# Kernel optimization log

Measured on AMD Instinct MI355X. Metric: run time of the kernel, lower is better.

The kernel has to match this reference:

```python
"""Two-layer hybrid decoder trunk (causal).

Even layers: one combined input projection whose columns are split between
  (A) stick-breaking attention, 8 heads x 64 (no softmax, no positions, strictly causal)
  (B) multi-scale causal pooling, 4 channel groups x 128 (windows 2/4/8/16)
  outputs concatenated -> one output projection.
Odd layers: (C) S5-style block-diagonal complex linear state-space layer
  (64 groups of 16 channels, 64 complex states per group) + GELU + GLU.
Every layer then cross-attends (4 heads) into 256 memory tokens and applies a
gated MLP with a width-3 causal depthwise convolution after the up-projection.
Pre-RMSNorm before every sub-layer, plain residual adds, final RMSNorm.

Inputs:  x (BATCH, SEQ, D_MODEL), mem (BATCH, 256, D_MODEL), parameters.
Output:  (BATCH, SEQ, D_MODEL).
"""
import math
import jax
import jax.numpy as jnp
from jax import lax

D_MODEL = 1024
BATCH = 16
SEQ = 2048
DEPTH = 2

N_EVEN = (DEPTH + 1) // 2
N_ODD = DEPTH // 2
SB_HEADS = 8
SB_HEAD_DIM = 64
SB_WIDTH = SB_HEADS * SB_HEAD_DIM
QUERY_BLOCK = 128
POOL_WINDOWS = (2, 4, 8, 16)
POOL_WIDTH = D_MODEL - SB_WIDTH
POOL_GROUP = POOL_WIDTH // len(POOL_WINDOWS)
AB_IN_WIDTH = 3 * SB_WIDTH + POOL_WIDTH
SSM_WIDTH = D_MODEL
SSM_GROUP = 16
SSM_GROUPS = SSM_WIDTH // SSM_GROUP
SSM_STATE = 64
DT_MIN = 1e-3
DT_MAX = 1e-1
MEM_LEN = 256
XA_HEADS = 4
XA_HEAD_DIM = D_MODEL // XA_HEADS
D_FF = 2816
CONV_WIDTH = 3
EPS = 1e-6


def rmsnorm(x, g):
    xf = x.astype(jnp.float32)
    xf = xf * lax.rsqrt(jnp.mean(xf * xf, axis=-1, keepdims=True) + EPS)
    return (xf * g.astype(jnp.float32)).astype(x.dtype)


def stick_breaking_attention(q, k, v):
    """q, k, v: (B, S, H, dh) -> (B, S, H, dh).
    A[t,s] = beta[t,s] * prod_{s<j<t} (1 - beta[t,j]), beta = sigmoid(q.k/sqrt(dh)), s < t."""
    seq = q.shape[1]
    scale = q.shape[-1] ** -0.5
    outs = []
    for t0 in range(0, seq, QUERY_BLOCK):
        t1 = t0 + QUERY_BLOCK
        z = jnp.einsum('bqhd,bkhd->bhqk', q[:, t0:t1], k[:, :t1]).astype(jnp.float32) * scale
        causal = jnp.arange(t1)[None, :] < (t0 + jnp.arange(QUERY_BLOCK))[:, None]
        log_beta = jax.nn.log_sigmoid(z)
        log_keep = jnp.where(causal, log_beta - z, 0.0)
        after = lax.cumsum(log_keep, axis=3, reverse=True) - log_keep
        w = jnp.where(causal, jnp.exp(log_beta + after), 0.0)
        outs.append(jnp.einsum('bhqk,bkhd->bqhd', w.astype(v.dtype), v[:, :t1]))
    return jnp.concatenate(outs, axis=1)


def multiscale_pool(u, w_grp, scale):
    """u: (B, S, POOL_WIDTH). Group g: trailing-window mean over POOL_WINDOWS[g]
    positions minus the token, then per-group linear map and per-channel scale."""
    bsz, seq, _ = u.shape
    ug = u.astype(jnp.float32).reshape(bsz, seq, len(POOL_WINDOWS), POOL_GROUP)
    cs = jnp.concatenate([jnp.zeros_like(ug[:, :1]), jnp.cumsum(ug, axis=1)], axis=1)
    t = jnp.arange(seq)
    pooled = []
    for g, win in enumerate(POOL_WINDOWS):
        cs_g = cs[:, :, g]
        lo = jnp.maximum(t + 1 - win, 0)
        cnt = jnp.minimum(t + 1, win).astype(jnp.float32)[None, :, None]
        mean = (cs_g[:, 1:] - cs_g[:, lo]) / cnt
        pooled.append(mean - ug[:, :, g])
    p = jnp.stack(pooled, axis=2)
    y = jnp.einsum('bsgc,gcd->bsgd', p, w_grp.astype(jnp.float32)).reshape(bsz, seq, POOL_WIDTH)
    return (y * scale.astype(jnp.float32)).astype(u.dtype)


def _complex_linear_combine(left, right):
    a1r, a1i, b1r, b1i = left
    a2r, a2i, b2r, b2i = right
    ar = a1r * a2r - a1i * a2i
    ai = a1r * a2i + a1i * a2r
    br = a2r * b1r - a2i * b1i + b2r
    bi = a2r * b1i + a2i * b1r + b2i
    return (ar, ai, br, bi)


def s5_ssm(u, lam_re, lam_im, log_dt, b_re, b_im, c_re, c_im, d_skip):
    """u: (B, S, SSM_WIDTH). Each group of 16 channels drives a 64-dim complex
    diagonal state (MIMO). ZOH discretisation; h_t = Lbar h_{t-1} + Bbar u_t;
    y = Re(C h) + D u. Returns float32 (B, S, SSM_WIDTH)."""
    bsz, seq, _ = u.shape
    f32 = jnp.float32
    uf = u.astype(f32)
    ug = uf.reshape(bsz, seq, SSM_GROUPS, SSM_GROUP)
    lam_re = lam_re.astype(f32)
    lam_im = lam_im.astype(f32)
    dt = jnp.exp(log_dt.astype(f32))[:, None]
    mag = jnp.exp(lam_re * dt)
    ang = lam_im * dt
    lb_re = mag * jnp.cos(ang)
    lb_im = mag * jnp.sin(ang)
    n_re = lb_re - 1.0
    den = lam_re * lam_re + lam_im * lam_im
    coef_re = (n_re * lam_re + lb_im * lam_im) / den
    coef_im = (lb_im * lam_re - n_re * lam_im) / den
    b_re = b_re.astype(f32)
    b_im = b_im.astype(f32)
    bb_re = coef_re[..., None] * b_re - coef_im[..., None] * b_im
    bb_im = coef_re[..., None] * b_im + coef_im[..., None] * b_re
    bu_re = jnp.einsum('bsgc,gpc->bsgp', ug, bb_re)
    bu_im = jnp.einsum('bsgc,gpc->bsgp', ug, bb_im)
    a_re = jnp.broadcast_to(lb_re, (1, seq) + lb_re.shape)
    a_im = jnp.broadcast_to(lb_im, (1, seq) + lb_im.shape)
    _, _, h_re, h_im = lax.associative_scan(
        _complex_linear_combine, (a_re, a_im, bu_re, bu_im), axis=1)
    y = (jnp.einsum('bsgp,gcp->bsgc', h_re, c_re.astype(f32))
         - jnp.einsum('bsgp,gcp->bsgc', h_im, c_im.astype(f32)))
    return y.reshape(bsz, seq, SSM_WIDTH) + d_skip.astype(f32) * uf


def memory_cross_attention(h, mem_n, w_q, w_kv, w_o):
    """h: (B, S, D), mem_n: (B, M, D) -> (B, S, D); 4-head softmax attention into memory."""
    bsz, seq, _ = h.shape
    m = mem_n.shape[1]
    q = (h @ w_q).reshape(bsz, seq, XA_HEADS, XA_HEAD_DIM)
    k, v = jnp.split(mem_n @ w_kv, 2, axis=-1)
    k = k.reshape(bsz, m, XA_HEADS, XA_HEAD_DIM)
    v = v.reshape(bsz, m, XA_HEADS, XA_HEAD_DIM)
    scores = jnp.einsum('bshd,bmhd->bhsm', q, k).astype(jnp.float32) * (XA_HEAD_DIM ** -0.5)
    p = jax.nn.softmax(scores, axis=-1).astype(v.dtype)
    o = jnp.einsum('bhsm,bmhd->bshd', p, v).reshape(bsz, seq, D_MODEL)
    return o @ w_o


def conv_gated_mlp(h, w_up, conv_w, conv_b, w_down):
    """Up-projection -> causal depthwise conv (3 taps) -> SiLU gate -> down-projection."""
    up = h @ w_up
    seq = up.shape[1]
    padded = jnp.pad(up, ((0, 0), (CONV_WIDTH - 1, 0), (0, 0)))
    conv = conv_b
    for i in range(CONV_WIDTH):
        conv = conv + conv_w[i] * padded[:, i:i + seq]
    val, gate = jnp.split(conv, 2, axis=-1)
    return (jax.nn.silu(gate) * val) @ w_down


def setup_inputs(seed: int = 0) -> dict:
    key = jax.random.key(seed)
    ks = iter(jax.random.split(key, 40))

    def nrm(shape, fan_in):
        return jax.random.normal(next(ks), shape, jnp.float32) * (fan_in ** -0.5)

    def gain(shape):
        return 1.0 + 0.02 * jax.random.normal(next(ks), shape, jnp.float32)

    n_arange = jnp.arange(SSM_STATE, dtype=jnp.float32)
    return {
        "x": jax.random.normal(next(ks), (BATCH, SEQ, D_MODEL), jnp.float32),
        "mem": jax.random.normal(next(ks), (BATCH, MEM_LEN, D_MODEL), jnp.float32),
        "norm_mix": gain((DEPTH, D_MODEL)),
        "norm_xattn": gain((DEPTH, D_MODEL)),
        "norm_ffn": gain((DEPTH, D_MODEL)),
        "norm_mem": gain((D_MODEL,)),
        "norm_final": gain((D_MODEL,)),
        "ab_w_in": nrm((N_EVEN, D_MODEL, AB_IN_WIDTH), D_MODEL),
        "pool_w": nrm((N_EVEN, len(POOL_WINDOWS), POOL_GROUP, POOL_GROUP), POOL_GROUP),
        "pool_scale": gain((N_EVEN, POOL_WIDTH)),
        "ab_w_out": nrm((N_EVEN, SB_WIDTH + POOL_WIDTH, D_MODEL), SB_WIDTH + POOL_WIDTH),
        "ssm_w_in": nrm((N_ODD, D_MODEL, SSM_WIDTH), D_MODEL),
        "ssm_lam_re": -0.5 + 0.01 * jax.random.normal(next(ks), (N_ODD, SSM_GROUPS, SSM_STATE), jnp.float32),
        "ssm_lam_im": math.pi * n_arange + 0.01 * jax.random.normal(next(ks), (N_ODD, SSM_GROUPS, SSM_STATE), jnp.float32),
        "ssm_log_dt": jax.random.uniform(next(ks), (N_ODD, SSM_GROUPS), jnp.float32,
                                         math.log(DT_MIN), math.log(DT_MAX)),
        "ssm_b_re": nrm((N_ODD, SSM_GROUPS, SSM_STATE, SSM_GROUP), 2 * SSM_GROUP),
        "ssm_b_im": nrm((N_ODD, SSM_GROUPS, SSM_STATE, SSM_GROUP), 2 * SSM_GROUP),
        "ssm_c_re": nrm((N_ODD, SSM_GROUPS, SSM_GROUP, SSM_STATE), SSM_STATE),
        "ssm_c_im": nrm((N_ODD, SSM_GROUPS, SSM_GROUP, SSM_STATE), SSM_STATE),
        "ssm_d": jax.random.normal(next(ks), (N_ODD, SSM_WIDTH), jnp.float32),
        "ssm_w_glu": nrm((N_ODD, SSM_WIDTH, 2 * D_MODEL), SSM_WIDTH),
        "xa_w_q": nrm((DEPTH, D_MODEL, D_MODEL), D_MODEL),
        "xa_w_kv": nrm((DEPTH, D_MODEL, 2 * D_MODEL), D_MODEL),
        "xa_w_o": nrm((DEPTH, D_MODEL, D_MODEL), D_MODEL),
        "ffn_w_up": nrm((DEPTH, D_MODEL, 2 * D_FF), D_MODEL),
        "ffn_conv_w": nrm((DEPTH, CONV_WIDTH, 2 * D_FF), CONV_WIDTH),
        "ffn_conv_b": 0.01 * jax.random.normal(next(ks), (DEPTH, 2 * D_FF), jnp.float32),
        "ffn_w_down": nrm((DEPTH, D_FF, D_MODEL), D_FF),
    }


def reference(x, mem, norm_mix, norm_xattn, norm_ffn, norm_mem, norm_final,
              ab_w_in, pool_w, pool_scale, ab_w_out,
              ssm_w_in, ssm_lam_re, ssm_lam_im, ssm_log_dt, ssm_b_re, ssm_b_im,
              ssm_c_re, ssm_c_im, ssm_d, ssm_w_glu,
              xa_w_q, xa_w_kv, xa_w_o,
              ffn_w_up, ffn_conv_w, ffn_conv_b, ffn_w_down):
    bsz, seq, _ = x.shape
    mem_n = rmsnorm(mem, norm_mem)
    for layer in range(DEPTH):
        h = rmsnorm(x, norm_mix[layer])
        if layer % 2 == 0:
            e = layer // 2
            proj = h @ ab_w_in[e]
            q, k, v, u = jnp.split(proj, [SB_WIDTH, 2 * SB_WIDTH, 3 * SB_WIDTH], axis=-1)
            q = q.reshape(bsz, seq, SB_HEADS, SB_HEAD_DIM)
            k = k.reshape(bsz, seq, SB_HEADS, SB_HEAD_DIM)
            v = v.reshape(bsz, seq, SB_HEADS, SB_HEAD_DIM)
            a_out = stick_breaking_attention(q, k, v).reshape(bsz, seq, SB_WIDTH)
            p_out = multiscale_pool(u, pool_w[e], pool_scale[e])
            mix = jnp.concatenate([a_out, p_out], axis=-1) @ ab_w_out[e]
        else:
            o = layer // 2
            u = h @ ssm_w_in[o]
            y = s5_ssm(u, ssm_lam_re[o], ssm_lam_im[o], ssm_log_dt[o], ssm_b_re[o],
                       ssm_b_im[o], ssm_c_re[o], ssm_c_im[o], ssm_d[o])
            glu = jax.nn.gelu(y).astype(x.dtype) @ ssm_w_glu[o]
            val, gate = jnp.split(glu, 2, axis=-1)
            mix = val * jax.nn.sigmoid(gate)
        x = x + mix
        x = x + memory_cross_attention(rmsnorm(x, norm_xattn[layer]), mem_n,
                                       xa_w_q[layer], xa_w_kv[layer], xa_w_o[layer])
        x = x + conv_gated_mlp(rmsnorm(x, norm_ffn[layer]), ffn_w_up[layer],
                               ffn_conv_w[layer], ffn_conv_b[layer], ffn_w_down[layer])
    return rmsnorm(x, norm_final)
```

## Files before the change

### kernel.hip

```cpp
#include <hip/hip_runtime.h>
#include <hip/hip_cooperative_groups.h>
#include <cstdio>
#include <cstdint>
namespace cg = cooperative_groups;

#ifndef MK_MULTI_LAUNCH
#define MK_MULTI_LAUNCH 0
#endif

#define LAS __attribute__((address_space(3)))
typedef unsigned short bf16_t;
typedef short bf16x8 __attribute__((ext_vector_type(8)));
typedef short s16x4 __attribute__((ext_vector_type(4)));
typedef float f32x4 __attribute__((ext_vector_type(4)));
typedef float f32x16 __attribute__((ext_vector_type(16)));
typedef unsigned u32x4 __attribute__((ext_vector_type(4)));
typedef unsigned u32x2 __attribute__((ext_vector_type(2)));

constexpr int MTOK = 32768, DM = 1024, SEQ = 2048, NBATCH = 16, DFF = 2816, DFF2 = 5632, MEMTOK = 4096;
constexpr int MHALF = 16384;
constexpr float EPS = 1e-6f;
constexpr float LOG2E = 1.4426950408889634f, LN2 = 0.6931471805599453f;

constexpr size_t MiB = 1u << 20;
// ... 645 lines not shown
    bf16_t* We = Wend + (size_t)g * 256 * 512;
    for (int idx = tid; idx < 256 * 64; idx += 512) {
        const int j = idx >> 6, k8 = (idx & 63) * 8; float v[8];
        if (j < 128) { const int p = j & 63, im = j >> 6, s = k8 >> 4, ci = k8 & 15; const float lr = Lre[(31 - s) * 64 + p], li = Lim[(31 - s) * 64 + p];
#pragma unroll
            for (int e = 0; e < 8; ++e) { const float br = Bre[p * 16 + ci + e], bi = Bim[p * 16 + ci + e]; v[e] = im ? (lr * bi + li * br) : (lr * br - li * bi); }
        } else {
#pragma unroll
            for (int e = 0; e < 8; ++e) v[e] = 0.f;
        }
        u32x4 w; w.x = cvt_pk_bf16(v[0], v[1]); w.y = cvt_pk_bf16(v[2], v[3]); w.z = cvt_pk_bf16(v[4], v[5]); w.w = cvt_pk_bf16(v[6], v[7]);
        *(u32x4*)(We + (size_t)j * 512 + k8) = w;
    }
    __syncthreads();
}


template <int W> __device__ __forceinline__ u32x4 pool_item(const bf16_t* up, int t) {
    const int cnt = (t + 1 < W) ? t + 1 : W;
    u32x4 v[W];
#pragma unroll
    for (int i = 0; i < W; ++i) v[i] = (i < cnt) ? *(const u32x4*)(up - (size_t)i * 1536) : (u32x4){0u, 0u, 0u, 0u};
    float s[8];
#pragma unroll
    for (int j = 0; j < 8; ++j) s[j] = 0.f;
#pragma unroll
    for (int i = 0; i < W; ++i) { s[0] += bflo(v[i].x); s[1] += bfhi(v[i].x); s[2] += bflo(v[i].y); s[3] += bfhi(v[i].y); s[4] += bflo(v[i].z); s[5] += bfhi(v[i].z); s[6] += bflo(v[i].w); s[7] += bfhi(v[i].w); }
    const float inv = 1.0f / (float)cnt;
    u32x4 w; w.x = cvt_pk_bf16(s[0] * inv - bflo(v[0].x), s[1] * inv - bfhi(v[0].x)); w.y = cvt_pk_bf16(s[2] * inv - bflo(v[0].y), s[3] * inv - bfhi(v[0].y));
    w.z = cvt_pk_bf16(s[4] * inv - bflo(v[0].z), s[5] * inv - bfhi(v[0].z)); w.w = cvt_pk_bf16(s[6] * inv - bflo(v[0].w), s[7] * inv - bfhi(v[0].w));
    return w;
}

__device__ __forceinline__ void bf8_to_f(const u32x4 v, float (&f)[8]) { f[0] = bflo(v.x); f[1] = bfhi(v.x); f[2] = bflo(v.y); f[3] = bfhi(v.y); f[4] = bflo(v.z); f[5] = bfhi(v.z); f[6] = bflo(v.w); f[7] = bfhi(v.w); }
template <int W> __device__ __forceinline__ void pool_segment(const bf16_t* up, bf16_t* op, int t0) {
    float s[8];
#pragma unroll
    for (int j = 0; j < 8; ++j) s[j] = 0.f;
#pragma unroll
    for (int i = 1; i < W; ++i) {
        u32x4 v = (u32x4){0u, 0u, 0u, 0u};
        if (t0 - i >= 0) v = *(const u32x4*)(up - (size_t)i * 1536);
        float f[8]; bf8_to_f(v, f);
#pragma unroll
        for (int j = 0; j < 8; ++j) s[j] += f[j];
    }
#pragma unroll 4
    for (int r = 0; r < 32; ++r) {
        const int t = t0 + r;
        const u32x4 vc = *(const u32x4*)(up + (size_t)r * 1536);
        u32x4 vo = (u32x4){0u, 0u, 0u, 0u};
        if (t - (W - 1) >= 0) vo = *(const u32x4*)(up + (size_t)(r - (W - 1)) * 1536);
        float fc[8], fo[8]; bf8_to_f(vc, fc); bf8_to_f(vo, fo);
        const float inv = 1.0f / (float)((t + 1 < W) ? t + 1 : W);
        float o[8];
#pragma unroll
        for (int j = 0; j < 8; ++j) { s[j] += fc[j]; o[j] = s[j] * inv - fc[j]; s[j] -= fo[j]; }
        u32x4 w; w.x = cvt_pk_bf16(o[0], o[1]); w.y = cvt_pk_bf16(o[2], o[3]); w.z = cvt_pk_bf16(o[4], o[5]); w.w = cvt_pk_bf16(o[6], o[7]);
        *(u32x4*)(op + (size_t)r * DM) = w;
    }
}

__device__ __forceinline__ int crow(int r, int hi) { return (r & 3) + 8 * (r >> 2) + 4 * hi; }
__device__ __forceinline__ void sb_attn_task(const bf16_t* __restrict__ QKU, const bf16_t* __restrict__ VT, bf16_t* __restrict__ CAT, int b, int h, int qb, int lane) {
    const int r32 = lane & 31, hi = lane >> 5;
    const size_t tok0 = (size_t)b * SEQ; const int q0 = qb * 32;
    const bf16_t* qp = QKU + (tok0 + q0 + r32) * 1536 + h * 64 + 8 * hi;
    bf16x8 qf[4];
#pragma unroll
    for (int j = 0; j < 4; ++j) qf[j] = *(const bf16x8*)(qp + 16 * j);
    const bf16_t* kp = QKU + (tok0 + r32) * 1536 + 512 + h * 64 + 8 * hi;
    const bf16_t* vp = VT + (size_t)(h * 64 + r32) * VT_LD + tok0 + 4 * hi;
    f32x16 o0, o1;
#pragma unroll
    for (int r = 0; r < 16; ++r) { o0[r] = 0.f; o1[r] = 0.f; }
    float carry = 1.0f;
    bf16x8 kf[4]; s16x4 va[2][4]; bf16x8 k1[4]; s16x4 v1[2][4];
#define SB_LOAD(KF, VA, K0) do { const int k0_ = (K0); \
        _Pragma("unroll") for (int j = 0; j < 4; ++j) KF[j] = *(const bf16x8*)(kp + (size_t)k0_ * 1536 + 16 * j); \
        _Pragma("unroll") for (int dh = 0; dh < 2; ++dh) _Pragma("unroll") for (int c = 0; c < 4; ++c) VA[dh][c] = *(const s16x4*)(vp + (size_t)dh * 32 * VT_LD + k0_ + 8 * c); } while (0)
    asm volatile("s_waitcnt vmcnt(0)" ::: "memory");
    SB_LOAD(kf, va, q0);
    SB_LOAD(k1, v1, qb > 0 ? q0 - 32 : q0);
    for (int kt = qb; kt >= 0; --kt) {
        bf16x8 kn[4]; s16x4 vn[2][4];
        SB_LOAD(kn, vn, kt >= 2 ? (kt - 2) * 32 : 0);
        f32x16 s;
#pragma unroll
        for (int r = 0; r < 16; ++r) s[r] = 0.f;
#pragma unroll
        for (int j = 0; j < 4; ++j) s = __builtin_amdgcn_mfma_f32_32x32x16_bf16(kf[j], qf[j], s, 0, 0, 0);
        const bool diag = (kt == qb);
        float omb[16], bt[16];
#pragma unroll
        for (int r = 0; r < 16; ++r) {
            const float z2 = fminf(s[r] * (0.125f * LOG2E), 100.0f);
            const float e = fexp2(z2);
            const float ob = frcp(1.0f + e);
            const bool valid = !diag || (crow(r, hi) < r32);
            omb[r] = valid ? ob : 1.0f; bt[r] = valid ? e * ob : 0.0f;
        }
        float gp[4], pg[4];
#pragma unroll
        for (int g = 0; g < 4; ++g) { gp[g] = (omb[4 * g] * omb[4 * g + 1]) * (omb[4 * g + 2] * omb[4 * g + 3]); pg[g] = partner32(gp[g], hi); }
        float tp[4];
        tp[3] = 1.0f; tp[2] = gp[3] * pg[3]; tp[1] = tp[2] * (gp[2] * pg[2]); tp[0] = tp[1] * (gp[1] * pg[1]);
        const float total = tp[0] * (gp[0] * pg[0]);
        float w[16];
#pragma unroll
        for (int g = 0; g < 4; ++g) {
            const float base = carry * tp[g] * (hi ? 1.0f : pg[g]);
            const float a3 = base, a2 = a3 * omb[4 * g + 3], a1 = a2 * omb[4 * g + 2], a0 = a1 * omb[4 * g + 1];
            w[4 * g + 3] = bt[4 * g + 3] * a3;
            w[4 * g + 2] = bt[4 * g + 2] * a2;
            w[4 * g + 1] = bt[4 * g + 1] * a1;
            w[4 * g + 0] = bt[4 * g + 0] * a0;
        }
        carry *= total;
        u32x4 p0, p1;
        p0.x = cvt_pk_bf16(w[0], w[1]); p0.y = cvt_pk_bf16(w[2], w[3]); p0.z = cvt_pk_bf16(w[4], w[5]); p0.w = cvt_pk_bf16(w[6], w[7]);
        p1.x = cvt_pk_bf16(w[8], w[9]); p1.y = cvt_pk_bf16(w[10], w[11]); p1.z = cvt_pk_bf16(w[12], w[13]); p1.w = cvt_pk_bf16(w[14], w[15]);
        const bf16x8 pb0 = __builtin_bit_cast(bf16x8, p0), pb1 = __builtin_bit_cast(bf16x8, p1);
#define VA8(dh, c) (bf16x8){va[dh][c][0], va[dh][c][1], va[dh][c][2], va[dh][c][3], va[dh][(c) + 1][0], va[dh][(c) + 1][1], va[dh][(c) + 1][2], va[dh][(c) + 1][3]}
        const bf16x8 a00 = VA8(0, 0), a02 = VA8(0, 2), a10 = VA8(1, 0), a12 = VA8(1, 2);
#undef VA8
        o0 = __builtin_amdgcn_mfma_f32_32x32x16_bf16(a00, pb0, o0, 0, 0, 0);
        o0 = __builtin_amdgcn_mfma_f32_32x32x16_bf16(a02, pb1, o0, 0, 0, 0);
        o1 = __builtin_amdgcn_mfma_f32_32x32x16_bf16(a10, pb0, o1, 0, 0, 0);
        o1 = __builtin_amdgcn_mfma_f32_32x32x16_bf16(a12, pb1, o1, 0, 0, 0);
        __builtin_amdgcn_sched_barrier(0);
        asm volatile("s_nop 15\n\ts_nop 15\n\ts_nop 15\n\ts_nop 15\n\ts_nop 15" ::: "memory");
        asm volatile("" :: "v"(a00), "v"(a02), "v"(a10), "v"(a12), "v"(pb0), "v"(pb1), "v"(kf[0]), "v"(kf[1]), "v"(kf[2]), "v"(kf[3]));
        __builtin_amdgcn_sched_barrier(0);
        if (__all(carry == 0.0f)) break;
#pragma unroll
        for (int j = 0; j < 4; ++j) { kf[j] = k1[j]; k1[j] = kn[j]; }
#pragma unroll
        for (int dh = 0; dh < 2; ++dh)
#pragma unroll
            for (int c = 0; c < 4; ++c) { va[dh][c] = v1[dh][c]; v1[dh][c] = vn[dh][c]; }
    }
#undef SB_LOAD
    bf16_t* op = CAT + (tok0 + q0 + r32) * DM + h * 64 + 4 * hi;
#pragma unroll
    for (int g = 0; g < 4; ++g) {
        u32x2 w0, w1;
        w0.x = cvt_pk_bf16(o0[4 * g], o0[4 * g + 1]); w0.y = cvt_pk_bf16(o0[4 * g + 2], o0[4 * g + 3]);
        w1.x = cvt_pk_bf16(o1[4 * g], o1[4 * g + 1]); w1.y = cvt_pk_bf16(o1[4 * g + 2], o1[4 * g + 3]);
        *(u32x2*)(op + 8 * g) = w0; *(u32x2*)(op + 32 + 8 * g) = w1;
    }
}


#define XB_TMO      128
#define XB_XCNT(j)  (256  + 64 * (j))
#define XB_XSUB(j)  (1280 + 64 * (j))
#define XB_XGEN(j)  (2304 + 64 * (j))
#define XB_TOP      3328
#define XB_TOPGEN   3392
#define XCD_BAR_WORDS 3456
#define XB_SPIN_CAP (1u << 22)
__device__ __forceinline__ unsigned xb_ld(unsigned* p)              { return __hip_atomic_load(p, __ATOMIC_RELAXED, __HIP_MEMORY_SCOPE_AGENT); }
__device__ __forceinline__ unsigned xb_add(unsigned* p, unsigned v) { return __hip_atomic_fetch_add(p, v, __ATOMIC_RELAXED, __HIP_MEMORY_SCOPE_AGENT); }
__device__ __forceinline__ unsigned xb_xcc_id() { return (unsigned)__builtin_amdgcn_s_getreg((3 << 11) | 20) & 0xFu; }
#define XB_SPIN(cond, bar) do { unsigned _sp = 0; while (cond) { __builtin_amdgcn_s_sleep(1); \
    if ((++_sp & 255u) == 0u) { if (xb_ld(&(bar)[XB_TMO])) break; if (_sp > XB_SPIN_CAP) { atomicAdd(&(bar)[XB_TMO], 1u); break; } } } } while (0)
__device__ __forceinline__ void xcd_barrier_complete(unsigned* bar, unsigned x, unsigned G, unsigned& nloc, unsigned& nx) {
    unsigned sum, cnt, mine, sp = 0u;
    for (;;) {
        sum = 0u; cnt = 0u; mine = 0u;
#pragma unroll
        for (unsigned j = 0; j < 16; ++j) { const unsigned c = xb_ld(&bar[XB_XCNT(j)]); sum += c; cnt += (c > 0u) ? 1u : 0u; mine = (j == x) ? c : mine; }
        if (sum == G) break;
        __builtin_amdgcn_s_sleep(1);
        if ((++sp & 255u) == 0u) { if (xb_ld(&bar[XB_TMO])) break; if (sp > XB_SPIN_CAP) { atomicAdd(&bar[XB_TMO], 1u); break; } }
    }
    nloc = mine > 0u ? mine : 1u; nx = cnt > 0u ? cnt : 1u;
}
__device__ __forceinline__ void xcd_barrier(unsigned* bar, volatile LAS unsigned* st, bool leader, unsigned G) {
    asm volatile("s_waitcnt vmcnt(0)" ::: "memory");
    __syncthreads();
    if (leader) {
        const unsigned x = xb_xcc_id();
        __builtin_amdgcn_s_waitcnt(0);
        unsigned nloc = st[0], nx = st[1];
        if (nloc == 0u) { xcd_barrier_complete(bar, x, G, nloc, nx); st[0] = nloc; st[1] = nx; }
        const unsigned old = xb_add(&bar[XB_XSUB(x)], 1u);
        const unsigned gen = old / nloc;
        if (old + 1u == (gen + 1u) * nloc) {
            __builtin_amdgcn_fence(__ATOMIC_RELEASE, "agent");
            asm volatile("s_waitcnt vmcnt(0)" ::: "memory");
            const unsigned og = xb_add(&bar[XB_TOP], 1u);
            const unsigned tg = og / nx;
            if (og + 1u == (tg + 1u) * nx) xb_add(&bar[XB_TOPGEN], 1u);
            else XB_SPIN(xb_ld(&bar[XB_TOPGEN]) == tg, bar);
            __builtin_amdgcn_fence(__ATOMIC_ACQUIRE, "agent");
            xb_add(&bar[XB_XGEN(x)], 1u);
            asm volatile("s_waitcnt vmcnt(0)" ::: "memory");
        } else {
            XB_SPIN(xb_ld(&bar[XB_XGEN(x)]) == gen, bar);
            __builtin_amdgcn_fence(__ATOMIC_ACQUIRE, "agent");
            asm volatile("s_waitcnt vmcnt(0)" ::: "memory");
        }
    }
    __syncthreads();
}

__global__ void __launch_bounds__(512) mega_fwd(Args a) {
    __builtin_assume(__builtin_amdgcn_workitem_id_y() == 0); __builtin_assume(__builtin_amdgcn_workitem_id_z() == 0);
    extern __shared__ __attribute__((aligned(16))) unsigned char lds_raw[];
    LAS unsigned char* lds = (LAS unsigned char*)lds_raw;
    LAS unsigned char* xl = lds + XL_OFF;
    cg::grid_group grid = cg::this_grid();
#if !MK_MULTI_LAUNCH
    {
        volatile LAS unsigned* st = (volatile LAS unsigned*)(lds + XBST_OFF);
        if (threadIdx.x == 0) { st[0] = 0u; st[1] = 0u; KArgs ap0 = kargs(); xb_add(&((unsigned*)ap0->ws)[XB_XCNT(xb_xcc_id())], 1u); }
        if (a.ph_lo < 0) grid.sync();
        __syncthreads();
    }
#endif
#if MK_MULTI_LAUNCH
    const int lo = a.ph_lo, hi = a.ph_hi;
    int ph = 0;
#endif
#define PH_VARS int tid = threadIdx.x; asm volatile("" : "+v"(tid)); const int lane = tid & 63, wave = __builtin_amdgcn_readfirstlane(tid >> 6); int G_ = gridDim.x, bid_ = blockIdx.x; asm volatile("" : "+s"(G_), "+s"(bid_)); const int G = G_, bid = bid_; \
    const int gw = bid * 8 + wave, NGW = G * 8, gt = bid * 512 + tid, NGT = G * 512; (void)lane; (void)gw; (void)NGW; (void)gt; (void)NGT; KArgs ap = kargs(); unsigned char* ws = ap->ws; float* X = ap->out; float* SSQ = (float*)(ws + WS_SSQ); bf16_t* XB = (bf16_t*)(ws + WS_XB); bf16_t* MEMN = (bf16_t*)(ws + WS_MEMN); (void)X; (void)SSQ; (void)XB; (void)MEMN;
#if MK_MULTI_LAUNCH
#define PHASE_ON (ph >= lo && ph < hi)
#define PHASE_END do { if (ph >= lo && ph + 1 < hi) grid.sync(); ++ph; } while (0)
#define LOCAL_SEAM PHASE_END
#else
#define PHASE_ON (true)
#define LOCAL_SEAM do { asm volatile("s_waitcnt vmcnt(0)" ::: "memory"); __syncthreads(); { int tl = threadIdx.x; asm volatile("" : "+v"(tl)); \
    if (tl == 0) { __builtin_amdgcn_fence(__ATOMIC_ACQUIRE, "agent"); asm volatile("s_waitcnt vmcnt(0)" ::: "memory"); } } __syncthreads(); } while (0)
#define PHASE_END do { KArgs apb = kargs(); int tb = threadIdx.x; asm volatile("" : "+v"(tb)); int Gb = gridDim.x; asm volatile("" : "+s"(Gb)); \
    xcd_barrier((unsigned*)apb->ws, (volatile LAS unsigned*)(lds + XBST_OFF), tb == 0, (unsigned)Gb); } while (0)
#endif

    if (PHASE_ON) { PH_VARS
        if (bid < 64) ssm_tables(ap, bid, lds, (bf16_t*)(ws + WS_TG), (bf16_t*)(ws + WS_WEND));
        LAS float* scr = (LAS float*)(lds + wave * 16384);
        const bool weighted = (G > 64);
        const int n_tw = weighted ? 64 * 8 : 0, n_nw = weighted ? (G - 64) * 8 : G * 8;
        const int spw = weighted ? 4 : 1, S = n_nw * spw + n_tw;
        const bool is_tw = weighted && bid < 64;
        const int slot0 = is_tw ? n_nw * spw + gw : (weighted ? (gw - 512) * 4 : gw), nslot = is_tw ? 1 : spw;
        if (!is_tw) {
            const int nb_ = weighted ? G - 64 : G, b_ = weighted ? bid - 64 : bid;
            for (int it = b_ + wave * nb_; it < 256; it += nb_ * 8) {
                const int g = it >> 6, cb = (it >> 2) & 15, nb = it & 3;
                const float* pw = ap->in[8] + (size_t)(g * 128 + cb * 8) * 128; const float* sc = ap->in[9] + g * 128;
                const float* wo = ap->in[10] + (size_t)(512 + g * 128) * 1024 + nb * 256 + lane * 4;
                f32x4 acc8[8];
#pragma unroll
                for (int j = 0; j < 8; ++j) acc8[j] = (f32x4){0.f, 0.f, 0.f, 0.f};
#pragma unroll 8
                for (int d = 0; d < 128; ++d) {
                    const f32x4 wv = *(const f32x4*)(wo + (size_t)d * 1024); const float sd = sc[d];
#pragma unroll
                    for (int j = 0; j < 8; ++j) acc8[j] += wv * (pw[j * 128 + d] * sd);
                }
                bf16_t* D = (bf16_t*)(ws + WS_WOUT) + (size_t)(nb * 256 + lane * 4) * 1024 + 512 + g * 128 + cb * 8;
#pragma unroll
                for (int e = 0; e < 4; ++e) {
                    u32x4 w; w.x = cvt_pk_bf16(acc8[0][e], acc8[1][e]); w.y = cvt_pk_bf16(acc8[2][e], acc8[3][e]); w.z = cvt_pk_bf16(acc8[4][e], acc8[5][e]); w.w = cvt_pk_bf16(acc8[6][e], acc8[7][e]);
                    *(u32x4*)(D + (size_t)e * 1024) = w;
                }
            }
        }
        {
            float tv[32]; TItem cur, nxt; bool have = false, have_next = false;
            int sl = 0, it = slot0;
            auto decode = [&](int item, TItem& t) -> bool {
                int r = item; const float* W = nullptr; const float* gk = nullptr; int N = 0; bf16_t* D = nullptr; int ldt = 0, mode = 0; bool found = false;
#define TJOB(Wp, Kk, Nn, Dp, Ld, Md, Gp) if (!found) { const int cnt = ((Kk) / 64) * ((Nn) / 32); if (r < cnt) { W = (Wp); N = (Nn); D = (bf16_t*)(Dp); ldt = (Ld); mode = (Md); gk = (Gp); found = true; } else r -= cnt; }
                TJOB(ap->in[7], 1024, 2048, ws + WS_WIN, 1024, 1, nullptr)
            TJOB(ap->in[10], 512, 1024, ws + WS_WOUT, 1024, 0, nullptr)
            TJOB(ap->in[11], 1024, 1024, ws + WS_WSSM, 1024, 0, ap->in[2] + 1024)
            TJOB(ap->in[20], 1024, 2048, ws + WS_WGLU, 1024, 2, nullptr)
#pragma unroll
            for (int l = 0; l < 2; ++l) {
                unsigned char* lb = ws + WS_LAYER + l * LAYER_STRIDE;
                TJOB(ap->in[22] + (size_t)l * 1024 * 2048, 1024, 2048, lb + LO_WKV, 1024, 0, nullptr)
                TJOB(ap->in[23] + (size_t)l * 1024 * 1024, 1024, 1024, lb + LO_WO, 1024, 0, nullptr)
                TJOB(ap->in[24] + (size_t)l * 1024 * DFF2, 1024, DFF2, lb + LO_WUP, 1024, 3, ap->in[4] + l * 1024)
                TJOB(ap->in[27] + (size_t)l * DFF * 1024, DFF, 1024, lb + LO_WDN, DFF, 0, nullptr)
            }
#undef TJOB
                if (!found) return false;
                const int nblk = N / 32, kb = r / nblk, nb = r % nblk, n0 = nb * 32;
                int drow0 = n0;
                if (mode == 1) drow0 = (n0 < 1024) ? n0 : (n0 < 1536 ? n0 + 512 : n0 - 512);
                else if (mode == 2) drow0 = (n0 < 1024) ? (256 * (n0 >> 7) + (n0 & 127)) : (256 * ((n0 - 1024) >> 7) + 128 + ((n0 - 1024) & 127));
                else if (mode == 3) drow0 = (n0 < DFF) ? (256 * (n0 >> 7) + (n0 & 127)) : (256 * ((n0 - DFF) >> 7) + 128 + ((n0 - DFF) & 127));
                t.W = W; t.gk = gk; t.D = D; t.N = N; t.ldt = ldt; t.drow0 = drow0; t.k0 = kb * 64; t.n0 = n0; return true;
            };
            auto advance = [&](TItem& t) -> bool {
                while (sl < nslot) { if (decode(it, t)) { it += S; return true; } ++sl; it = slot0 + sl; }
                return false;
            };
            have = advance(cur);
            if (have) titem_load(tv, cur, lane);
            while (have) {
                titem_to_lds(tv, scr, lane);
                have_next = advance(nxt);
                if (have_next) titem_load(tv, nxt, lane);
                titem_store(cur, scr, lane);
                cur = nxt; have = have_next;
            }
        }
        for (int it = gt; it < 2 * 1024 * 256; it += NGT) {
            const int l = it >> 18, e = it & 262143, k = e >> 8, n4 = (e & 255) * 4;
            const f32x4 w = *(const f32x4*)(ap->in[21] + (size_t)l * 1048576 + (size_t)k * 1024 + n4); const float gk = ap->in[3][l * 1024 + k];
            u32x2 o; o.x = cvt_pk_bf16(w[0] * gk, w[1] * gk); o.y = cvt_pk_bf16(w[2] * gk, w[3] * gk);
            *(u32x2*)((bf16_t*)(ws + WS_LAYER + l * LAYER_STRIDE + LO_WQ) + (size_t)k * 1024 + n4) = o;
        }
        for (int r = gw; r < MEMTOK / 4; r += NGW) rms_rows4_to_bf16(ap->in[1] + (size_t)r * 4 * DM, ap->in[5], MEMN + (size_t)r * 4 * DM, lane);
        for (int r = gw; r < MTOK / 4; r += NGW) rms_rows4_to_bf16(ap->in[0] + (size_t)r * 4 * DM, ap->in[2], XB + (size_t)r * 4 * DM, lane);
        __syncthreads();
    }
    PHASE_END;

    if (PHASE_ON) { PH_VARS
        bf16_t* WIN = (bf16_t*)(ws + WS_WIN);
        { pg8::SchedStd S; S.init(XB, 256 * 2048, WIN, 256 * 2048, 128, 6, G, bid);
          pg8::EpiStore E{(bf16_t*)(ws + WS_QKU), 1536, nullptr, 0, 1.0f, 0};
          pg8::gemm_phase(lds, xl, 1024, 1024, 1024, S, E); }
        { pg8::SchedStd S; S.init(WIN + (size_t)1536 * 1024, 256 * 2048, XB, 256 * 2048, 2, 128, G, bid);
          pg8::EpiStore E{(bf16_t*)(ws + WS_VT), VT_LD, nullptr, 0, 1.0f, 0};
          pg8::gemm_phase(lds, xl, 1024, 1024, 1024, S, E); }
        for (int j = 0; j < 4; ++j) {
            const int l = j >> 1, isv = j & 1;
            bf16_t* WKV = (bf16_t*)(ws + WS_LAYER + l * LAYER_STRIDE + LO_WKV);
            const int c = (bid + 64 * (j + 1)) % G;
            pg8::SchedStd S;
            S.init(MEMN, 256 * 2048, WKV + (size_t)isv * 1024 * 1024, 256 * 2048, 16, 4, G, c);
            pg8::EpiStore E{isv ? (bf16_t*)(ws + WS_MEMVT + l * MEMVT_STRIDE) : (bf16_t*)(ws + WS_MEMK + l * 8 * MiB), 1024, nullptr, 0, 1.0f, 0};
            pg8::gemm_phase(lds, xl, 1024, 1024, 1024, S, E);
        }
    }
    PHASE_END;

    if (PHASE_ON) { PH_VARS
        const bf16_t* QKU = (const bf16_t*)(ws + WS_QKU); bf16_t* CAT = (bf16_t*)(ws + WS_CAT);
        for (int it = gt; it < 64 * (MTOK / 32); it += NGT) {
            const int ch = it & 63, seg = it >> 6, g = ch >> 4;
            const bf16_t* up = QKU + (size_t)seg * 32 * 1536 + 1024 + ch * 8;
            bf16_t* op = CAT + (size_t)seg * 32 * DM + 512 + ch * 8;
            const int t0 = (seg * 32) & (SEQ - 1);
            if (g == 0) pool_segment<2>(up, op, t0); else if (g == 1) pool_segment<4>(up, op, t0); else if (g == 2) pool_segment<8>(up, op, t0); else pool_segment<16>(up, op, t0);
        }
        for (int task = gw; task < 128 * 64; task += NGW) {
            const int bh = task >> 6; int qb = task & 63; if ((bh >> 5) & 1) qb = 63 - qb;
            sb_attn_task(QKU, (const bf16_t*)(ws + WS_VT), CAT, bh >> 3, bh & 7, qb, lane);
        }
    }
    PHASE_END;

    if (PHASE_ON) { PH_VARS
        pg8::SchedStd S; S.init(ws + WS_CAT, 256 * 2048, ws + WS_WOUT, 256 * 2048, 128, 4, G, bid);
        pg8::EpiResid E{ap->in[0], XB, SSQ};
        pg8::gemm_phase(lds, xl, 1024, 1024, 1024, S, E);
        pg8::SchedG SG{(const char*)(ws + WS_MEMK), (const char*)(ws + WS_LAYER + LO_WQ), G, bid};
        pg8::EpiStore EG{(bf16_t*)(ws + WS_GT), 1024, nullptr, 0, 1.0f, 0};
        pg8::gemm_phase(lds, xl, 1024, 1024, 256, SG, EG);
    }
    PHASE_END;

#pragma nounroll
    for (int layer = 0; layer < 2; ++layer) {
        if (layer == 1) {
            if (PHASE_ON) { PH_VARS
                pg8::SchedStd S; S.init(XB, 256 * 2048, ws + WS_WSSM, 256 * 2048, 128, 4, G, bid);
                pg8::EpiStore E{(bf16_t*)(ws + WS_UG), 0, SSQ, 16, 1.0f, 1};
                pg8::gemm_phase(lds, xl, 1024, 1024, 1024, S, E);
            }
            PHASE_END;
            if (PHASE_ON) { PH_VARS
                pg8::SchedS2 S{(const char*)(ws + WS_UG), (const char*)(ws + WS_WEND), G, bid};
                pg8::EpiHend E{(float*)(ws + WS_HEND)};
                pg8::gemm_phase(lds, xl, 640, 512, 512, S, E);
            }
            PHASE_END;
            if (PHASE_ON) { PH_VARS
                bf16_t* UG = (bf16_t*)(ws + WS_UG); const float* HE = (const float*)(ws + WS_HEND);
                for (int it = gt; it < NBATCH * 64 * 64; it += NGT) {
                    const int p = it & 63, g = (it >> 6) & 63, b = it >> 12;
                    const float dt = expf(ap->in[14][g]);
                    const float mag = expf(32.0f * (ap->in[12][g * 64 + p] * dt)), ang = 32.0f * (ap->in[13][g * 64 + p] * dt);
                    const float lr = mag * cosf(ang), li = mag * sinf(ang);
                    float hr = 0.f, hi_ = 0.f;
                    for (int c0 = 0; c0 < 64; c0 += 8) {
                        const size_t row0 = (size_t)g * 1024 + b * 64 + c0;
                        float er[8], ei[8];
#pragma unroll
                        for (int j = 0; j < 8; ++j) { er[j] = HE[(row0 + j) * 128 + p]; ei[j] = HE[(row0 + j) * 128 + 64 + p]; }
#pragma unroll
                        for (int j = 0; j < 8; ++j) {
                            UG[(row0 + j) * 640 + 512 + p] = (bf16_t)(cvt_pk_bf16(hr, 0.f) & 0xffffu);
                            UG[(row0 + j) * 640 + 576 + p] = (bf16_t)(cvt_pk_bf16(hi_, 0.f) & 0xffffu);
                            const float nr = lr * hr - li * hi_ + er[j], ni = lr * hi_ + li * hr + ei[j];
                            hr = nr; hi_ = ni;
                        }
                    }
                }
            }
            PHASE_END;
            if (PHASE_ON) { PH_VARS
                pg8::SchedS4 S{(const char*)(ws + WS_UG), (const char*)(ws + WS_TG), G, bid};
                pg8::EpiSsmY E{(const bf16_t*)(ws + WS_UG), ap->in[19], (bf16_t*)(ws + WS_YG)};
                pg8::gemm_phase(lds, xl, 640, 640, 640, S, E);
            }
            PHASE_END;
            if (PHASE_ON) { PH_VARS
                pg8::SchedStd S; S.init(ws + WS_YG, 256 * 2048, ws + WS_WGLU, 256 * 2048, 128, 8, G, bid);
                pg8::EpiGlu E{XB, SSQ};
                pg8::gemm_phase(lds, xl, 1024, 1024, 1024, S, E);
            }
            PHASE_END;
        }
        if (PHASE_ON) { PH_VARS
            pg8::SchedXS2 S{(const char*)XB, (const char*)(ws + WS_GT + (size_t)layer * 32 * MiB), G, bid};
            pg8::EpiSoftmax E{(bf16_t*)(ws + WS_P), SSQ, layer == 0 ? 16 : 32, 0.0625f};
            pg8::gemm_phase(lds, xl, 1024, 1024, 1024, S, E);
        }
        if (PHASE_ON) { PH_VARS
            unsigned char* lb = ws + WS_LAYER + layer * LAYER_STRIDE;
            pg8::SchedVW S{(const char*)(lb + LO_WO), (const char*)(ws + WS_MEMVT + layer * MEMVT_STRIDE), G, bid};
            pg8::EpiStore E{(bf16_t*)(ws + WS_QX), 1024, nullptr, 0, 1.0f, 0};
            pg8::gemm_phase(lds, xl, 1024, 1024, 256, S, E);
        }
        PHASE_END;
        if (PHASE_ON) { PH_VARS
            pg8::SchedXOut S{(const char*)(ws + WS_P), (const char*)(ws + WS_QX), G, bid};
            pg8::EpiResid E{nullptr, XB, SSQ};
            pg8::gemm_phase(lds, xl, 1024, 1024, 1024, S, E);
        }
        PHASE_END;
        if (PHASE_ON) { PH_VARS
            unsigned char* lb = ws + WS_LAYER + layer * LAYER_STRIDE;
            pg8::SchedStd S; S.init(XB, 256 * 2048, lb + LO_WUP, 256 * 2048, 128, 22, G, bid);
            pg8::EpiUpConv E{(bf16_t*)(ws + WS_H), (bf16_t*)(ws + WS_HALO), SSQ, ap->in[25] + (size_t)layer * 3 * DFF2, ap->in[26] + (size_t)layer * DFF2};
            pg8::gemm_phase(lds, xl, 1024, 1024, 1024, S, E);
        }
        PHASE_END;
        if (PHASE_ON) { PH_VARS
            const bf16_t* HALO = (const bf16_t*)(ws + WS_HALO); bf16_t* H = (bf16_t*)(ws + WS_H);
            const float* cw = ap->in[25] + (size_t)layer * 3 * DFF2; const float* cb = ap->in[26] + (size_t)layer * DFF2;
            pg8::SchedStd S0; S0.init(ws + WS_H, 256u * DFF * 2, ws, 0u, 128, 4, G, bid);
            pg8::Unit uu;
            for (int ui = 0; S0.next(ui, uu); ++ui) {
                const int pm = uu.pm;
                if ((pm & 7) == 0) continue;
                for (int it = tid; it < 2 * 352; it += 512) {
                    const int chk = it % 352, rr = it / 352, c0 = chk * 8;
                    const bf16_t* cur = HALO + (size_t)(pm * 4 + rr) * DFF2;
                    const bf16_t* p1 = rr ? HALO + (size_t)(pm * 4) * DFF2 : HALO + (size_t)(pm * 4 - 1) * DFF2;
                    const bf16_t* p2 = rr ? HALO + (size_t)(pm * 4 - 1) * DFF2 : HALO + (size_t)(pm * 4 - 2) * DFF2;
                    float o[8];
                    const u32x4 av = *(const u32x4*)(cur + c0), ag = *(const u32x4*)(cur + DFF + c0);
                    const u32x4 a1 = *(const u32x4*)(p1 + c0), g1 = *(const u32x4*)(p1 + DFF + c0), a2 = *(const u32x4*)(p2 + c0), g2 = *(const u32x4*)(p2 + DFF + c0);
                    const float v0[8] = {bflo(av.x), bfhi(av.x), bflo(av.y), bfhi(av.y), bflo(av.z), bfhi(av.z), bflo(av.w), bfhi(av.w)};
                    const float g0[8] = {bflo(ag.x), bfhi(ag.x), bflo(ag.y), bfhi(ag.y), bflo(ag.z), bfhi(ag.z), bflo(ag.w), bfhi(ag.w)};
                    const float v1[8] = {bflo(a1.x), bfhi(a1.x), bflo(a1.y), bfhi(a1.y), bflo(a1.z), bfhi(a1.z), bflo(a1.w), bfhi(a1.w)};
                    const float gg1[8] = {bflo(g1.x), bfhi(g1.x), bflo(g1.y), bfhi(g1.y), bflo(g1.z), bfhi(g1.z), bflo(g1.w), bfhi(g1.w)};
                    const float v2[8] = {bflo(a2.x), bfhi(a2.x), bflo(a2.y), bfhi(a2.y), bflo(a2.z), bfhi(a2.z), bflo(a2.w), bfhi(a2.w)};
                    const float gg2[8] = {bflo(g2.x), bfhi(g2.x), bflo(g2.y), bfhi(g2.y), bflo(g2.z), bfhi(g2.z), bflo(g2.w), bfhi(g2.w)};
    #pragma unroll
                    for (int j = 0; j < 8; ++j) {
                        const int c = c0 + j;
                        const float cv = cb[c] + cw[c] * v2[j] + cw[DFF2 + c] * v1[j] + cw[2 * DFF2 + c] * v0[j];
                        const float cgt = cb[DFF + c] + cw[DFF + c] * gg2[j] + cw[DFF2 + DFF + c] * gg1[j] + cw[2 * DFF2 + DFF + c] * g0[j];
                        o[j] = cv * cgt * frcp(1.0f + fexp(-cgt));
                    }
                    u32x4 w; w.x = cvt_pk_bf16(o[0], o[1]); w.y = cvt_pk_bf16(o[2], o[3]); w.z = cvt_pk_bf16(o[4], o[5]); w.w = cvt_pk_bf16(o[6], o[7]);
                    *(u32x4*)(H + (size_t)(pm * 256 + rr) * DFF + c0) = w;
                }
            }
        }
        LOCAL_SEAM;
        if (PHASE_ON) { PH_VARS
            unsigned char* lb = ws + WS_LAYER + layer * LAYER_STRIDE;
            pg8::SchedStd S; S.init(ws + WS_H, 256u * DFF * 2, lb + LO_WDN, 256u * DFF * 2, 128, 4, G, bid);
            pg8::EpiResid E{nullptr, XB, SSQ};
            pg8::gemm_phase(lds, xl, DFF, DFF, DFF, S, E);
        }
        PHASE_END;
    }

    if (PHASE_ON) { PH_VARS
        for (int m4 = gw; m4 < MTOK / 4; m4 += NGW) {
            const f32x4* gr = (const f32x4*)ap->in[6] + lane;
            f32x4 v[4][4]; float sq[4];
#pragma unroll
            for (int r = 0; r < 4; ++r)
#pragma unroll
                for (int j = 0; j < 4; ++j) { const u32x2 o = *((const u32x2*)(XB + (size_t)(m4 * 4 + r) * DM) + lane + 64 * j); v[r][j] = (f32x4){bflo(o.x), bfhi(o.x), bflo(o.y), bfhi(o.y)}; }
#pragma unroll
            for (int r = 0; r < 4; ++r) { sq[r] = 0.f;
#pragma unroll
                for (int j = 0; j < 4; ++j) sq[r] += (v[r][j].x * v[r][j].x + v[r][j].y * v[r][j].y) + (v[r][j].z * v[r][j].z + v[r][j].w * v[r][j].w); }
#pragma unroll
            for (int r = 0; r < 4; ++r) sq[r] = 1.f / sqrtf(wave_sum(sq[r]) * (1.f / DM) + EPS);
#pragma unroll
            for (int j = 0; j < 4; ++j) { const f32x4 gg = gr[64 * j];
#pragma unroll
                for (int r = 0; r < 4; ++r) *((f32x4*)(X + (size_t)(m4 * 4 + r) * DM) + lane + 64 * j) = v[r][j] * sq[r] * gg; }
// ... 38 lines not shown
```

Measured before the change: 2.418 ms.

## Share stick-breaking K/V tiles across a workgroup via double-buffered LDS

Replaces the per-wave stick-breaking attention task with a per-workgroup block. Eight waves each own an adjacent 32-query block and share K and V tiles that are staged through double-buffered LDS, walking key tiles backward from the diagonal. This removes the redundant global K/V loads each wave made separately. In exchange, each step needs a workgroup barrier and an LDS flag vote for early exit, so every wave waits for the slowest one. The causal work is also unequal across the eight waves, and the hard-coded s_nop padding adds idle cycles.

```diff
diff --git a/kernel.hip b/kernel.hip
--- a/kernel.hip
+++ b/kernel.hip
@@ -821,6 +821,104 @@
 }
 
 
+constexpr int SBK_PITCH = 144, SBV_PITCH = 80, SBK_BYTES = 32 * SBK_PITCH, SBV_BYTES = 64 * SBV_PITCH, SB_BUF = SBK_BYTES + SBV_BYTES;
+__device__ __forceinline__ void sb_attn_block(const bf16_t* __restrict__ QKU, const bf16_t* __restrict__ VT, bf16_t* __restrict__ CAT, int b, int h, int qb0,
+                                              LAS unsigned char* lds, int tid, int wave, int lane) {
+    const int r32 = lane & 31, hi = lane >> 5;
+    const size_t tok0 = (size_t)b * SEQ; const int qb = qb0 + wave, q0 = qb * 32;
+    const bf16_t* qp = QKU + (tok0 + q0 + r32) * 1536 + h * 64 + 8 * hi;
+    bf16x8 qf[4];
+#pragma unroll
+    for (int j = 0; j < 4; ++j) qf[j] = *(const bf16x8*)(qp + 16 * j);
+    f32x16 o0, o1;
+#pragma unroll
+    for (int r = 0; r < 16; ++r) { o0[r] = 0.f; o1[r] = 0.f; }
+    float carry = 1.0f; bool done = false;
+    LAS unsigned* flg = (LAS unsigned*)(lds + 2 * SB_BUF);
+    const bool isk = tid < 256; const int t2 = tid & 255;
+    const bf16_t* gsrc = isk ? QKU + (tok0 + (t2 >> 3)) * 1536 + 512 + h * 64 + (t2 & 7) * 8
+                             : VT + (size_t)(h * 64 + (t2 >> 2)) * VT_LD + tok0 + (t2 & 3) * 8;
+    const size_t gstep = isk ? (size_t)32 * 1536 : (size_t)32;
+    const int ldst = isk ? (t2 >> 3) * SBK_PITCH + (t2 & 7) * 16 : SBK_BYTES + (t2 >> 2) * SBV_PITCH + (t2 & 3) * 16;
+    const int ktop = qb0 + 7;
+    u32x4 stg = *(const u32x4*)(gsrc + (size_t)ktop * gstep);
+    *(LAS u32x4*)(lds + (ktop & 1) * SB_BUF + ldst) = stg;
+    __syncthreads();
+    for (int kt = ktop; kt >= 0; --kt) {
+        if (kt > 0) stg = *(const u32x4*)(gsrc + (size_t)(kt - 1) * gstep);
+        LAS unsigned char* kb = lds + (kt & 1) * SB_BUF; LAS unsigned char* vb = kb + SBK_BYTES;
+        if (kt <= qb && !done) {
+            bf16x8 kf[4]; s16x4 va[2][4];
+#pragma unroll
+            for (int j = 0; j < 4; ++j) kf[j] = *(const LAS bf16x8*)(kb + r32 * SBK_PITCH + (16 * j + 8 * hi) * 2);
+#pragma unroll
+            for (int dh = 0; dh < 2; ++dh)
+#pragma unroll
+                for (int c = 0; c < 4; ++c) va[dh][c] = *(const LAS s16x4*)(vb + (dh * 32 + r32) * SBV_PITCH + (8 * c + 4 * hi) * 2);
+            f32x16 s;
+#pragma unroll
+            for (int r = 0; r < 16; ++r) s[r] = 0.f;
+#pragma unroll
+            for (int j = 0; j < 4; ++j) s = __builtin_amdgcn_mfma_f32_32x32x16_bf16(kf[j], qf[j], s, 0, 0, 0);
+            const bool diag = (kt == qb);
+            float omb[16], bt[16];
+#pragma unroll
+            for (int r = 0; r < 16; ++r) {
+                const float z2 = fminf(s[r] * (0.125f * LOG2E), 100.0f);
+                const float e = fexp2(z2);
+                const float ob = frcp(1.0f + e);
+                const bool valid = !diag || (crow(r, hi) < r32);
+                omb[r] = valid ? ob : 1.0f; bt[r] = valid ? e * ob : 0.0f;
+            }
+            float gp[4], pg[4];
+#pragma unroll
+            for (int g = 0; g < 4; ++g) { gp[g] = (omb[4 * g] * omb[4 * g + 1]) * (omb[4 * g + 2] * omb[4 * g + 3]); pg[g] = partner32(gp[g], hi); }
+            float tp[4];
+            tp[3] = 1.0f; tp[2] = gp[3] * pg[3]; tp[1] = tp[2] * (gp[2] * pg[2]); tp[0] = tp[1] * (gp[1] * pg[1]);
+            const float total = tp[0] * (gp[0] * pg[0]);
+            float w[16];
+#pragma unroll
+            for (int g = 0; g < 4; ++g) {
+                const float base = carry * tp[g] * (hi ? 1.0f : pg[g]);
+                const float a3 = base, a2 = a3 * omb[4 * g + 3], a1 = a2 * omb[4 * g + 2], a0 = a1 * omb[4 * g + 1];
+                w[4 * g + 3] = bt[4 * g + 3] * a3; w[4 * g + 2] = bt[4 * g + 2] * a2; w[4 * g + 1] = bt[4 * g + 1] * a1; w[4 * g + 0] = bt[4 * g + 0] * a0;
+            }
+            carry *= total;
+            u32x4 p0, p1;
+            p0.x = cvt_pk_bf16(w[0], w[1]); p0.y = cvt_pk_bf16(w[2], w[3]); p0.z = cvt_pk_bf16(w[4], w[5]); p0.w = cvt_pk_bf16(w[6], w[7]);
+            p1.x = cvt_pk_bf16(w[8], w[9]); p1.y = cvt_pk_bf16(w[10], w[11]); p1.z = cvt_pk_bf16(w[12], w[13]); p1.w = cvt_pk_bf16(w[14], w[15]);
+            const bf16x8 pb0 = __builtin_bit_cast(bf16x8, p0), pb1 = __builtin_bit_cast(bf16x8, p1);
+#define VA8(dh, c) (bf16x8){va[dh][c][0], va[dh][c][1], va[dh][c][2], va[dh][c][3], va[dh][(c) + 1][0], va[dh][(c) + 1][1], va[dh][(c) + 1][2], va[dh][(c) + 1][3]}
+            const bf16x8 a00 = VA8(0, 0), a02 = VA8(0, 2), a10 = VA8(1, 0), a12 = VA8(1, 2);
+#undef VA8
+            o0 = __builtin_amdgcn_mfma_f32_32x32x16_bf16(a00, pb0, o0, 0, 0, 0);
+            o0 = __builtin_amdgcn_mfma_f32_32x32x16_bf16(a02, pb1, o0, 0, 0, 0);
+            o1 = __builtin_amdgcn_mfma_f32_32x32x16_bf16(a10, pb0, o1, 0, 0, 0);
+            o1 = __builtin_amdgcn_mfma_f32_32x32x16_bf16(a12, pb1, o1, 0, 0, 0);
+            __builtin_amdgcn_sched_barrier(0);
+            asm volatile("s_nop 15\n\ts_nop 15\n\ts_nop 15\n\ts_nop 15\n\ts_nop 15" ::: "memory");
+            asm volatile("" :: "v"(a00), "v"(a02), "v"(a10), "v"(a12), "v"(pb0), "v"(pb1), "v"(kf[0]), "v"(kf[1]), "v"(kf[2]), "v"(kf[3]));
+            __builtin_amdgcn_sched_barrier(0);
+            if (__all(carry == 0.0f) || kt == 0) done = true;
+        }
+        if (kt > 0) *(LAS u32x4*)(lds + ((kt - 1) & 1) * SB_BUF + ldst) = stg;
+        if (lane == 0) flg[(kt & 1) * 8 + wave] = done ? 1u : 0u;
+        __syncthreads();
+        const u32x4 f0 = *(const LAS u32x4*)(flg + (kt & 1) * 8), f1 = *(const LAS u32x4*)(flg + (kt & 1) * 8 + 4);
+        if ((f0.x & f0.y & f0.z & f0.w & f1.x & f1.y & f1.z & f1.w) != 0u) break;
+    }
+    bf16_t* op = CAT + (tok0 + q0 + r32) * DM + h * 64 + 4 * hi;
+#pragma unroll
+    for (int g = 0; g < 4; ++g) {
+        u32x2 w0, w1;
+        w0.x = cvt_pk_bf16(o0[4 * g], o0[4 * g + 1]); w0.y = cvt_pk_bf16(o0[4 * g + 2], o0[4 * g + 3]);
+        w1.x = cvt_pk_bf16(o1[4 * g], o1[4 * g + 1]); w1.y = cvt_pk_bf16(o1[4 * g + 2], o1[4 * g + 3]);
+        *(u32x2*)(op + 8 * g) = w0; *(u32x2*)(op + 32 + 8 * g) = w1;
+    }
+    __syncthreads();
+}
+
+
 #define XB_TMO      128
 #define XB_XCNT(j)  (256  + 64 * (j))
 #define XB_XSUB(j)  (1280 + 64 * (j))
@@ -1020,9 +1118,9 @@
             const int t0 = (seg * 32) & (SEQ - 1);
             if (g == 0) pool_segment<2>(up, op, t0); else if (g == 1) pool_segment<4>(up, op, t0); else if (g == 2) pool_segment<8>(up, op, t0); else pool_segment<16>(up, op, t0);
         }
-        for (int task = gw; task < 128 * 64; task += NGW) {
-            const int bh = task >> 6; int qb = task & 63; if ((bh >> 5) & 1) qb = 63 - qb;
-            sb_attn_task(QKU, (const bf16_t*)(ws + WS_VT), CAT, bh >> 3, bh & 7, qb, lane);
+        for (int wt = bid; wt < 128 * 8; wt += G) {
+            const int bh = wt >> 3, blk = wt & 7;
+            sb_attn_block(QKU, (const bf16_t*)(ws + WS_VT), CAT, bh >> 3, bh & 7, blk * 8, lds, tid, wave, lane);
         }
     }
     PHASE_END;
```

New measurement: 2.392 ms. Within noise of the previous version (-1.0%).
